# Optimization experiments

Measured on AMD Instinct MI355X. Metric: run time of the kernel, lower is better.

Reference implementation:

```python
"""Hybrid decoder residual block (macaron FFN / parallel gated token mixers / macaron FFN).

Per layer:
  x = x + 1/2 * SwiGLU_1(RMSNorm(x))
  h = RMSNorm(x)
  p = h @ W_in   (single combined projection, columns partitioned among the
                  short-conv channels [B | C | v_c] and the attention heads [q | k | v])
  conv branch : y_c = W_c_out( B * causal_depthwise_conv3( C * v_c ) )
  attn branch : y_a = W_a_out( SWA-GQA with sinks, window 128, QK-RMSNorm, NoPE )
  gates       : [g_c, g_a] = sigmoid(h @ W_g + b_g)   (per-channel, one per branch)
  x = x + W_out( g_c * y_c + g_a * y_a )
  x = x + 1/2 * SwiGLU_2(RMSNorm(x))

Inputs : x (BATCH, SEQ, D_MODEL) float32 plus per-layer weights stacked on a leading DEPTH axis.
Output : (BATCH, SEQ, D_MODEL).
"""
import jax, jax.numpy as jnp
from jax import lax

D_MODEL = 1024
BATCH = 32
SEQ = 2048
DEPTH = 1

CONV_WIDTH = D_MODEL
CONV_K = 3
N_Q_HEADS = 16
N_KV_HEADS = 2
HEAD_DIM = 64
ATTN_WIDTH = N_Q_HEADS * HEAD_DIM
KV_WIDTH = N_KV_HEADS * HEAD_DIM
GROUP = N_Q_HEADS // N_KV_HEADS
WINDOW = 128
BLOCK = 128
PROJ_WIDTH = 3 * CONV_WIDTH + ATTN_WIDTH + 2 * KV_WIDTH
D_FF = 2816
FFN_RESIDUAL = 0.5
N_BRANCHES = 2
EPS = 1e-6
NEG_INF = -1e30


def rms_norm(x, w):
    xf = x.astype(jnp.float32)
    y = xf * lax.rsqrt(jnp.mean(xf * xf, axis=-1, keepdims=True) + EPS)
    return (y * w.astype(jnp.float32)).astype(x.dtype)


def swiglu(x, w_gate, w_up, w_down):
    return (jax.nn.silu(x @ w_gate) * (x @ w_up)) @ w_down


def causal_depthwise_conv(z, w):
    S = z.shape[1]
    zp = jnp.pad(z, ((0, 0), (CONV_K - 1, 0), (0, 0)))
    y = zp[:, 0:S] * w[0]
    for k in range(1, CONV_K):
        y = y + zp[:, k:k + S] * w[k]
    return y


def sliding_window_attention(q, k, v, sinks):
    B, S = q.shape[0], q.shape[1]
    nb = S // BLOCK
    qb = q.reshape(B, nb, BLOCK, N_KV_HEADS, GROUP, HEAD_DIM)
    pad = jnp.zeros((B, BLOCK, N_KV_HEADS, HEAD_DIM), k.dtype)
    kp = jnp.concatenate([pad, k], axis=1).reshape(B, nb + 1, BLOCK, N_KV_HEADS, HEAD_DIM)
    vp = jnp.concatenate([pad, v], axis=1).reshape(B, nb + 1, BLOCK, N_KV_HEADS, HEAD_DIM)
    kb = jnp.concatenate([kp[:, :-1], kp[:, 1:]], axis=2)
    vb = jnp.concatenate([vp[:, :-1], vp[:, 1:]], axis=2)
    scale = HEAD_DIM ** -0.5
    scores = jnp.einsum('bnqhgd,bnkhd->bnhgqk', qb, kb).astype(jnp.float32) * scale
    qpos = jnp.arange(BLOCK)[:, None] + BLOCK
    kpos = jnp.arange(2 * BLOCK)[None, :]
    band = (kpos <= qpos) & (qpos - kpos < WINDOW)
    not_pad = (jnp.arange(nb)[:, None, None] > 0) | (kpos[None] >= BLOCK)
    mask = band[None] & not_pad
    scores = jnp.where(mask[None, :, None, None], scores, NEG_INF)
    sink = sinks.astype(jnp.float32).reshape(N_KV_HEADS, GROUP)[None, None, :, :, None, None]
    sink = jnp.broadcast_to(sink, scores.shape[:-1] + (1,))
    probs = jax.nn.softmax(jnp.concatenate([scores, sink], axis=-1), axis=-1)[..., :-1]
    out = jnp.einsum('bnhgqk,bnkhd->bnqhgd', probs.astype(v.dtype), vb)
    return out.reshape(B, S, ATTN_WIDTH)


def setup_inputs(seed: int = 0) -> dict:
    key = jax.random.key(seed)
    ks = jax.random.split(key, 24)
    L, D = DEPTH, D_MODEL

    def w(k, shape, fan_in):
        return jax.random.normal(k, shape, jnp.float32) * fan_in ** -0.5

    def gain(k, shape):
        return 1.0 + 0.05 * jax.random.normal(k, shape, jnp.float32)

    return {
        "x": jax.random.normal(ks[0], (BATCH, SEQ, D), jnp.float32),
        "ffn1_norm": gain(ks[1], (L, D)),
        "ffn1_w_gate": w(ks[2], (L, D, D_FF), D),
        "ffn1_w_up": w(ks[3], (L, D, D_FF), D),
        "ffn1_w_down": w(ks[4], (L, D_FF, D), D_FF),
        "mix_norm": gain(ks[5], (L, D)),
        "w_in": w(ks[6], (L, D, PROJ_WIDTH), D),
        "conv_w": w(ks[7], (L, CONV_K, CONV_WIDTH), CONV_K),
        "q_norm": gain(ks[8], (L, HEAD_DIM)),
        "k_norm": gain(ks[9], (L, HEAD_DIM)),
        "sinks": 0.5 * jax.random.normal(ks[10], (L, N_Q_HEADS), jnp.float32),
        "w_conv_out": w(ks[11], (L, CONV_WIDTH, D), CONV_WIDTH),
        "w_attn_out": w(ks[12], (L, ATTN_WIDTH, D), ATTN_WIDTH),
        "w_branch_gate": w(ks[13], (L, D, N_BRANCHES * D), D),
        "b_branch_gate": 0.02 * jax.random.normal(ks[14], (L, N_BRANCHES * D), jnp.float32),
        "w_out": w(ks[15], (L, D, D), D),
        "ffn2_norm": gain(ks[16], (L, D)),
        "ffn2_w_gate": w(ks[17], (L, D, D_FF), D),
        "ffn2_w_up": w(ks[18], (L, D, D_FF), D),
        "ffn2_w_down": w(ks[19], (L, D_FF, D), D_FF),
    }


def reference(x, ffn1_norm, ffn1_w_gate, ffn1_w_up, ffn1_w_down, mix_norm, w_in, conv_w,
              q_norm, k_norm, sinks, w_conv_out, w_attn_out, w_branch_gate, b_branch_gate,
              w_out, ffn2_norm, ffn2_w_gate, ffn2_w_up, ffn2_w_down):
    B, S = x.shape[0], x.shape[1]
    for l in range(DEPTH):
        x = x + FFN_RESIDUAL * swiglu(rms_norm(x, ffn1_norm[l]), ffn1_w_gate[l], ffn1_w_up[l], ffn1_w_down[l])

        h = rms_norm(x, mix_norm[l])
        p = h @ w_in[l]
        c0 = 3 * CONV_WIDTH
        gb, gc, vc = jnp.split(p[..., :c0], 3, axis=-1)
        q = p[..., c0:c0 + ATTN_WIDTH].reshape(B, S, N_Q_HEADS, HEAD_DIM)
        k = p[..., c0 + ATTN_WIDTH:c0 + ATTN_WIDTH + KV_WIDTH].reshape(B, S, N_KV_HEADS, HEAD_DIM)
        v = p[..., c0 + ATTN_WIDTH + KV_WIDTH:].reshape(B, S, N_KV_HEADS, HEAD_DIM)

        y_conv = (gb * causal_depthwise_conv(gc * vc, conv_w[l])) @ w_conv_out[l]

        q = rms_norm(q, q_norm[l])
        k = rms_norm(k, k_norm[l])
        y_attn = sliding_window_attention(q, k, v, sinks[l]) @ w_attn_out[l]

        g = jax.nn.sigmoid(h @ w_branch_gate[l] + b_branch_gate[l]).reshape(B, S, N_BRANCHES, D_MODEL)
        merged = g[:, :, 0] * y_conv + g[:, :, 1] * y_attn
        x = x + merged @ w_out[l]

        x = x + FFN_RESIDUAL * swiglu(rms_norm(x, ffn2_norm[l]), ffn2_w_gate[l], ffn2_w_up[l], ffn2_w_down[l])
    return x
```

## Files before the change

kernel.hip:

```cpp
#include <hip/hip_runtime.h>
#include <hip/hip_cooperative_groups.h>
#include <cstdio>
#include <cstdint>
namespace cg = cooperative_groups;

#ifndef MK_N_LAUNCHES
#define MK_N_LAUNCHES 1
#endif

#define LAS __attribute__((address_space(3)))
typedef unsigned short bf16_t;
typedef short bf16x8 __attribute__((ext_vector_type(8)));
typedef float f32x4 __attribute__((ext_vector_type(4)));
typedef float f32x16 __attribute__((ext_vector_type(16)));
typedef unsigned u32x4 __attribute__((ext_vector_type(4)));
typedef unsigned u32x2 __attribute__((ext_vector_type(2)));
typedef float f32x2_t __attribute__((ext_vector_type(2)));
typedef __bf16 bf16x2_t __attribute__((ext_vector_type(2)));

constexpr int M = 65536, D = 1024, FF = 2816, SEQ = 2048;
constexpr int NP = 6400;
constexpr int PC_C = 0, PC_VC = 1024, PC_B = 2048, PC_Q = 3072, PC_K = 4096, PC_V = 4224, PC_GC = 4352, PC_GA = 5376;
constexpr float EPS = 1e-6f;
constexpr float LOG2E = 1.4426950408889634f;

constexpr size_t MiB = 1u << 20;
constexpr size_t WS_W1 = 0;
constexpr size_t WS_W2 = 11 * MiB;
constexpr size_t WS_W3 = 17 * MiB;
constexpr size_t WS_W4 = 30 * MiB;
constexpr size_t WS_W5 = 34 * MiB;
constexpr size_t WS_W6 = 36 * MiB;
constexpr size_t WS_W7 = 47 * MiB;
constexpr size_t WS_PART1 = 53 * MiB;
constexpr size_t WS_PART2 = 57 * MiB;
constexpr size_t WS_XN = 64 * MiB;
constexpr size_t WS_P = 192 * MiB;
constexpr size_t WS_X2G = WS_P;
constexpr size_t WS_H = WS_P + 128 * MiB;
constexpr size_t WS_END = WS_P + 800 * MiB;

constexpr int RING_BYTES = 131072;
constexpr int LDS_BYTES = 147456;

__device__ __forceinline__ unsigned cvtpk(float lo, float hi) { f32x2_t v = {lo, hi}; bf16x2_t b = __builtin_convertvector(v, bf16x2_t); return __builtin_bit_cast(unsigned, b); }
__device__ __forceinline__ float bflo(unsigned w) { return __uint_as_float(w << 16); }
__device__ __forceinline__ float bfhi(unsigned w) { return __uint_as_float(w & 0xffff0000u); }
__device__ __forceinline__ float sigmoidf_(float z) { return __builtin_amdgcn_rcpf(1.f + __expf(-z)); }
__device__ __forceinline__ float rstd_from_parts(const float* p) {
    const f32x4 a = *(const f32x4*)p;
    return rsqrtf(((a.x + a.y) + (a.z + a.w)) * (1.0f / 1024.0f) + EPS);
}

namespace pg8 {
constexpr int BM = 256, BK = 64, HALF = 128, HTB = HALF * BK * 2, STAGE_BYTES = 8 * HTB, NXCD = 8, WGM = 8;
__host__ __device__ __forceinline__ int lds_byte(int r, int c) { const int st = (r >> 4) * 2 + (c >> 5), rr = r & 15, cc = c & 31, ob = rr * 64 + cc * 2; return st * 1024 + (ob ^ (((ob >> 9) & 1) << 5)); }
__host__ __device__ __forceinline__ void stage_rc(int b, int& R, int& C) { const int st = b / 1024, sb = b % 1024, swz = sb ^ (((sb >> 9) & 1) << 5); R = (st >> 1) * 16 + swz / 64; C = (st & 1) * 32 + (swz % 64) / 2; }
__host__ __device__ __forceinline__ int perm32(int rho) { const int n = rho >> 4, i = rho & 15; return 8 * (i >> 2) + 4 * n + (i & 3); }

struct Unit { int pm, pn; };
struct Gemm { const bf16_t* A; const bf16_t* Bt; int lda, N, K; };

struct StaticOrder {
    int nM, nN, nwg, G, c;
    __device__ void init(int Mr, int N, int G_, int c_) { nM = Mr / BM; nN = N / BM; nwg = nM * nN; G = G_; c = c_; }
    __device__ bool next(int i, Unit& u) const {
        const long L = (long)i * G + c; if (L >= nwg) return false;
        int wgid = (int)L; { const int q = nwg / NXCD, r = nwg % NXCD, xcd = wgid % NXCD, off = wgid / NXCD; wgid = (xcd < r ? xcd * (q + 1) : r * (q + 1) + (xcd - r) * q) + off; }
        const int nig = WGM * nN, gid = wgid / nig, fm = gid * WGM, gsz = (nM - fm) < WGM ? (nM - fm) : WGM;
        u.pm = fm + ((wgid % nig) % gsz); u.pn = (wgid % nig) / gsz; return true;
    }
};

typedef f32x4 Acc[2][2][4][2];

struct EpiSwiglu {
    static constexpr bool HAS_MID = false; static constexpr int MID_T = -1;
    bf16_t* H; const float* part;
    __device__ __forceinline__ void mid(Acc&, const Unit&, int, int, int, int) const {}
    __device__ __forceinline__ void operator()(const Acc& acc, const Unit& u, int wr, int wc, int fr, int fq) const {
        const int row0 = u.pm * BM + wr * 64 + fr, col0 = u.pn * HALF + wc * 32 + 8 * fq;
#pragma unroll
        for (int ai = 0; ai < 2; ++ai)
#pragma unroll
            for (int m = 0; m < 4; ++m) {
                const int row = row0 + ai * HALF + m * 16;
                const float rs = part ? rstd_from_parts(part + (size_t)row * 4) : 1.0f;
                float h[8];
#pragma unroll
                for (int n = 0; n < 2; ++n)
#pragma unroll
                    for (int i = 0; i < 4; ++i) { const float g = acc[ai][0][m][n][i] * rs, up = acc[ai][1][m][n][i] * rs; h[4 * n + i] = g * sigmoidf_(g) * up; }
                u32x4 w; w.x = cvtpk(h[0], h[1]); w.y = cvtpk(h[2], h[3]); w.z = cvtpk(h[4], h[5]); w.w = cvtpk(h[6], h[7]);
                *(u32x4*)(H + (size_t)row * FF + col0) = w;
            }
    }
};

template <int MODE> struct EpiResid {
    static constexpr bool HAS_MID = false; static constexpr int MID_T = -1;
    const float* basef; const bf16_t* baseb; float* outf; bf16_t* outb; float alpha; float* part; LAS float* red;
    __device__ __forceinline__ void mid(Acc&, const Unit&, int, int, int, int) const {}
    __device__ __forceinline__ void operator()(const Acc& acc, const Unit& u, int wr, int wc, int fr, int fq) const {
        const int row0 = u.pm * BM + wr * 64 + fr, col0 = u.pn * BM + wc * 32 + 8 * fq;
#pragma unroll
        for (int ai = 0; ai < 2; ++ai)
#pragma unroll
            for (int m = 0; m < 4; ++m) {
                const int row = row0 + ai * HALF + m * 16; float ss = 0.f;
#pragma unroll
                for (int bj = 0; bj < 2; ++bj) {
                    const size_t off = (size_t)row * D + col0 + bj * HALF;
                    f32x4 b0, b1;
                    if (MODE == 0) { b0 = *(const f32x4*)(basef + off); b1 = *(const f32x4*)(basef + off + 4); }
                    else { const u32x4 w = *(const u32x4*)(baseb + off); b0 = (f32x4){bflo(w.x), bfhi(w.x), bflo(w.y), bfhi(w.y)}; b1 = (f32x4){bflo(w.z), bfhi(w.z), bflo(w.w), bfhi(w.w)}; }
                    const f32x4 v0 = b0 + acc[ai][bj][m][0] * alpha, v1 = b1 + acc[ai][bj][m][1] * alpha;
                    if (MODE == 2) { *(f32x4*)(outf + off) = v0; *(f32x4*)(outf + off + 4) = v1; }
                    else {
                        ss += (v0.x * v0.x + v0.y * v0.y) + (v0.z * v0.z + v0.w * v0.w) + (v1.x * v1.x + v1.y * v1.y) + (v1.z * v1.z + v1.w * v1.w);
                        u32x4 w; w.x = cvtpk(v0.x, v0.y); w.y = cvtpk(v0.z, v0.w); w.z = cvtpk(v1.x, v1.y); w.w = cvtpk(v1.z, v1.w); *(u32x4*)(outb + off) = w;
                    }
                }
                if (MODE != 2) { ss += __shfl_xor(ss, 16); ss += __shfl_xor(ss, 32); if (fq == 0) red[(ai * HALF + wr * 64 + m * 16 + fr) * 4 + wc] = ss; }
            }
        if (MODE != 2) {
            asm volatile("s_waitcnt lgkmcnt(0)" ::: "memory"); __builtin_amdgcn_s_barrier(); asm volatile("" ::: "memory");
            const int t = threadIdx.x;
            if (t < 256) { const f32x4 r = *(const LAS f32x4*)(red + t * 4); part[(size_t)(u.pm * BM + t) * 4 + u.pn] = (r.x + r.y) + (r.z + r.w); }
            asm volatile("s_waitcnt lgkmcnt(0)" ::: "memory"); __builtin_amdgcn_s_barrier(); asm volatile("" ::: "memory");
        }
    }
};

struct EpiProj {
    static constexpr bool HAS_MID = false; static constexpr int MID_T = -1;
    bf16_t* P; const float* part; const float* bias;
    __device__ __forceinline__ void mid(Acc&, const Unit&, int, int, int, int) const {}
    __device__ __forceinline__ void operator()(const Acc& acc, const Unit& u, int wr, int wc, int fr, int fq) const {
        const int row0 = u.pm * BM + wr * 64 + fr, col0 = u.pn * BM + wc * 32 + 8 * fq; const bool gate = u.pn >= 17;
        f32x4 bv[2][2];
#pragma unroll
        for (int bj = 0; bj < 2; ++bj)
#pragma unroll
            for (int n = 0; n < 2; ++n) bv[bj][n] = gate ? *(const f32x4*)(bias + (col0 - PC_GC) + bj * HALF + 4 * n) : (f32x4){0.f, 0.f, 0.f, 0.f};
#pragma unroll
        for (int ai = 0; ai < 2; ++ai)
#pragma unroll
            for (int m = 0; m < 4; ++m) {
                const int row = row0 + ai * HALF + m * 16; const float rs = rstd_from_parts(part + (size_t)row * 4);
#pragma unroll
                for (int bj = 0; bj < 2; ++bj) {
                    f32x4 v0 = acc[ai][bj][m][0] * rs + bv[bj][0], v1 = acc[ai][bj][m][1] * rs + bv[bj][1];
                    if (gate) { v0.x = sigmoidf_(v0.x); v0.y = sigmoidf_(v0.y); v0.z = sigmoidf_(v0.z); v0.w = sigmoidf_(v0.w); v1.x = sigmoidf_(v1.x); v1.y = sigmoidf_(v1.y); v1.z = sigmoidf_(v1.z); v1.w = sigmoidf_(v1.w); }
                    u32x4 w; w.x = cvtpk(v0.x, v0.y); w.y = cvtpk(v0.z, v0.w); w.z = cvtpk(v1.x, v1.y); w.w = cvtpk(v1.z, v1.w);
                    *(u32x4*)(P + (size_t)row * NP + col0 + bj * HALF) = w;
                }
            }
    }
};

struct EpiMix {
    static constexpr bool HAS_MID = true; static constexpr int MID_T = 16;
    const bf16_t* P; bf16_t* out;
    __device__ __forceinline__ void mid(Acc& acc, const Unit& u, int wr, int wc, int fr, int fq) const {
        int row0 = u.pm * BM + wr * 64 + fr; const int col0 = u.pn * BM + wc * 32 + 8 * fq;
        asm volatile("" : "+v"(row0));
#pragma unroll
        for (int ai = 0; ai < 2; ++ai)
#pragma unroll
            for (int m = 0; m < 4; ++m) {
                const int row = row0 + ai * HALF + m * 16;
#pragma unroll
                for (int bj = 0; bj < 2; ++bj) {
                    const bf16_t* pr = P + (size_t)row * NP + col0 + bj * HALF;
                    const u32x4 gc = *(const u32x4*)(pr + PC_GC), ga = *(const u32x4*)(pr + PC_GA);
                    f32x4 r0, r1;
                    r0.x = bflo(gc.x) * __builtin_amdgcn_rcpf(fmaxf(bflo(ga.x), 1e-30f)); r0.y = bfhi(gc.x) * __builtin_amdgcn_rcpf(fmaxf(bfhi(ga.x), 1e-30f));
                    r0.z = bflo(gc.y) * __builtin_amdgcn_rcpf(fmaxf(bflo(ga.y), 1e-30f)); r0.w = bfhi(gc.y) * __builtin_amdgcn_rcpf(fmaxf(bfhi(ga.y), 1e-30f));
                    r1.x = bflo(gc.z) * __builtin_amdgcn_rcpf(fmaxf(bflo(ga.z), 1e-30f)); r1.y = bfhi(gc.z) * __builtin_amdgcn_rcpf(fmaxf(bfhi(ga.z), 1e-30f));
                    r1.z = bflo(gc.w) * __builtin_amdgcn_rcpf(fmaxf(bflo(ga.w), 1e-30f)); r1.w = bfhi(gc.w) * __builtin_amdgcn_rcpf(fmaxf(bfhi(ga.w), 1e-30f));
                    acc[ai][bj][m][0] *= r0; acc[ai][bj][m][1] *= r1;
                }
                if (m & 1) asm volatile("" ::: "memory");
            }
    }
    __device__ __forceinline__ void operator()(const Acc& acc, const Unit& u, int wr, int wc, int fr, int fq) const {
        const int row0 = u.pm * BM + wr * 64 + fr, col0 = u.pn * BM + wc * 32 + 8 * fq;
#pragma unroll
        for (int ai = 0; ai < 2; ++ai)
#pragma unroll
            for (int m = 0; m < 4; ++m) {
                const int row = row0 + ai * HALF + m * 16;
#pragma unroll
                for (int bj = 0; bj < 2; ++bj) {
                    const u32x4 ga = *(const u32x4*)(P + (size_t)row * NP + col0 + bj * HALF + PC_GA);
                    f32x4 g0, g1;
                    g0.x = fmaxf(bflo(ga.x), 1e-30f); g0.y = fmaxf(bfhi(ga.x), 1e-30f); g0.z = fmaxf(bflo(ga.y), 1e-30f); g0.w = fmaxf(bfhi(ga.y), 1e-30f);
                    g1.x = fmaxf(bflo(ga.z), 1e-30f); g1.y = fmaxf(bfhi(ga.z), 1e-30f); g1.z = fmaxf(bflo(ga.w), 1e-30f); g1.w = fmaxf(bfhi(ga.w), 1e-30f);
                    const f32x4 v0 = acc[ai][bj][m][0] * g0, v1 = acc[ai][bj][m][1] * g1;
                    u32x4 w; w.x = cvtpk(v0.x, v0.y); w.y = cvtpk(v0.z, v0.w); w.z = cvtpk(v1.x, v1.y); w.w = cvtpk(v1.z, v1.w);
                    *(u32x4*)(out + (size_t)row * D + col0 + bj * HALF) = w;
                }
            }
    }
};

template <class Epi>
__device__ __forceinline__ void gemm_phase(LAS unsigned char* lds, const Gemm g, const StaticOrder& S, const Epi& E) {
    const int tid = threadIdx.x, wid = __builtin_amdgcn_readfirstlane(tid >> 6), lane = tid & 63, wr = wid >> 2, wc = wid & 3, fr = lane & 15, fq = lane >> 4;
    const int K = g.K, nt = K / BK, lda = g.lda;
    unsigned voffA[2], voffB[2];
#pragma unroll
    for (int i = 0; i < 2; ++i) { int R, C; stage_rc(tid * 16 + i * 8192, R, C); const int Rb = (R & ~31) + perm32(R & 31);
        voffA[i] = (unsigned)(R * lda + C) * 2u; voffB[i] = (unsigned)(Rb * K + C) * 2u; }
    const size_t kstep = (size_t)(BK * 2);
    const size_t hstepA = (size_t)HALF * lda * 2, hstepB = (size_t)HALF * K * 2;
    const size_t tstepA = 2 * hstepA, tstepB = 2 * hstepB;
    const unsigned ldsw = (unsigned)wid * 1024u;
    const int aoff = lds_byte(wr * 64 + fr, fq * 8), boff = lds_byte(wc * 32 + fr, fq * 8);
#define PG8_SA(b, h) (((b) * 2 + (h)) * HTB)
#define PG8_SB(b, h) ((4 + (b) * 2 + (h)) * HTB)
#define PG8_STAGE(bufoff, gbase, voff) do { _Pragma("unroll") for (int _i = 0; _i < 2; ++_i) \
        __builtin_amdgcn_global_load_lds((const unsigned*)((const char*)(gbase) + (voff)[_i]), (LAS unsigned*)(lds + (bufoff) + ldsw + _i * 8192), 16, 0, 0); } while (0)
#define PG8_LDA(dst, b, h) do { _Pragma("unroll") for (int m = 0; m < 4; ++m) _Pragma("unroll") for (int k = 0; k < 2; ++k) dst[m][k] = *(const LAS bf16x8*)(lds + PG8_SA(b, h) + aoff + m * 2048 + k * 1024); } while (0)
#define PG8_LDB(dst, b, h) do { _Pragma("unroll") for (int n = 0; n < 2; ++n) _Pragma("unroll") for (int k = 0; k < 2; ++k) dst[n][k] = *(const LAS bf16x8*)(lds + PG8_SB(b, h) + boff + n * 2048 + k * 1024); } while (0)
#define PG8_MMA(ai, bj, At, Bt) do { __builtin_amdgcn_s_setprio(1); _Pragma("unroll") for (int m = 0; m < 4; ++m) _Pragma("unroll") for (int n = 0; n < 2; ++n) _Pragma("unroll") for (int k = 0; k < 2; ++k) \
        acc[ai][bj][m][n] = __builtin_amdgcn_mfma_f32_16x16x32_bf16(Bt[n][k], At[m][k], acc[ai][bj][m][n], 0, 0, 0); __builtin_amdgcn_s_setprio(0); } while (0)
#define PG8_WAIT_V(n) asm volatile("s_waitcnt vmcnt(" #n ")" ::: "memory")
#define PG8_WAIT_L(n) asm volatile("s_waitcnt lgkmcnt(" #n ")" ::: "memory")
#define PG8_BAR __builtin_amdgcn_s_barrier()
#define PG8_SCHED __builtin_amdgcn_sched_barrier(0)
    Unit cur, nxt; int ui = 0;
    if (!S.next(0, cur)) return;
    Acc acc;
#pragma unroll
    for (int a = 0; a < 2; ++a)
#pragma unroll
        for (int b = 0; b < 2; ++b)
#pragma unroll
            for (int m = 0; m < 4; ++m)
#pragma unroll
                for (int n = 0; n < 2; ++n) acc[a][b][m][n] = (f32x4){0.f, 0.f, 0.f, 0.f};
    bf16x8 At[4][2], B0[2][2], B1[2][2];
    const char* cA = (const char*)g.A + (size_t)cur.pm * tstepA; const char* cB = (const char*)g.Bt + (size_t)cur.pn * tstepB;
    PG8_STAGE(PG8_SB(0, 0), cB, voffB); PG8_STAGE(PG8_SB(0, 1), cB + hstepB, voffB); PG8_STAGE(PG8_SA(0, 0), cA, voffA); PG8_STAGE(PG8_SA(0, 1), cA + hstepA, voffA);
    if (wr == 1) PG8_BAR;
    PG8_WAIT_V(2); PG8_BAR;
    PG8_STAGE(PG8_SB(1, 0), cB + kstep, voffB); PG8_STAGE(PG8_SA(1, 0), cA + kstep, voffA); PG8_STAGE(PG8_SB(1, 1), cB + hstepB + kstep, voffB);
    PG8_WAIT_V(6); PG8_BAR;
    for (;;) {
        const bool has_next = S.next(ui + 1, nxt);
        const char* nA = has_next ? (const char*)g.A + (size_t)nxt.pm * tstepA : cA; const char* nB = has_next ? (const char*)g.Bt + (size_t)nxt.pn * tstepB : cB;
        for (int t = 0; t < nt; t += 2) {
            if constexpr (Epi::HAS_MID) { if (t == Epi::MID_T) { E.mid(acc, cur, wr, wc, fr, fq); PG8_SCHED; } }
            const bool last = (t == nt - 2);
            const char* a1 = cA + (size_t)(t + 1) * kstep;
            const char* a2 = last ? nA : cA + (size_t)(t + 2) * kstep; const char* b2 = last ? nB : cB + (size_t)(t + 2) * kstep;
            const char* a3 = a2 + kstep; const char* b3 = b2 + kstep;
            PG8_LDB(B0, 0, 0); PG8_LDB(B1, 0, 1); PG8_SCHED; PG8_LDA(At, 0, 0); PG8_STAGE(PG8_SA(1, 1), a1 + hstepA, voffA);
            PG8_WAIT_V(8); PG8_WAIT_L(0); PG8_BAR; PG8_MMA(0, 0, At, B0); PG8_MMA(0, 1, At, B1); PG8_BAR; PG8_SCHED;
            PG8_LDA(At, 0, 1); PG8_STAGE(PG8_SB(0, 0), b2, voffB); PG8_STAGE(PG8_SB(0, 1), b2 + hstepB, voffB); PG8_STAGE(PG8_SA(0, 0), a2, voffA);
            PG8_WAIT_V(8); PG8_WAIT_L(0); PG8_BAR; PG8_MMA(1, 0, At, B0); PG8_MMA(1, 1, At, B1); PG8_BAR; PG8_SCHED;
            PG8_LDB(B0, 1, 0); PG8_LDB(B1, 1, 1); PG8_SCHED; PG8_LDA(At, 1, 0); PG8_STAGE(PG8_SA(0, 1), a2 + hstepA, voffA);
            PG8_WAIT_V(8); PG8_WAIT_L(0); PG8_BAR; PG8_MMA(0, 0, At, B0); PG8_MMA(0, 1, At, B1); PG8_BAR; PG8_SCHED;
            PG8_LDA(At, 1, 1); PG8_STAGE(PG8_SB(1, 0), b3, voffB); PG8_STAGE(PG8_SB(1, 1), b3 + hstepB, voffB); PG8_STAGE(PG8_SA(1, 0), a3, voffA);
            PG8_WAIT_V(8); PG8_WAIT_L(0); PG8_BAR; PG8_MMA(1, 0, At, B0); PG8_MMA(1, 1, At, B1); PG8_BAR; PG8_SCHED;
        }
        if (wr == 0) PG8_BAR;
        E(acc, cur, wr, wc, fr, fq);
        if (!has_next) break;
#pragma unroll
        for (int a = 0; a < 2; ++a)
#pragma unroll
            for (int b = 0; b < 2; ++b)
#pragma unroll
                for (int m = 0; m < 4; ++m)
#pragma unroll
                    for (int n = 0; n < 2; ++n) acc[a][b][m][n] = (f32x4){0.f, 0.f, 0.f, 0.f};
        cur = nxt; cA = nA; cB = nB; ++ui;
        if (wr == 1) PG8_BAR;
    }
    PG8_WAIT_V(0);
    PG8_BAR;
#undef PG8_SA
#undef PG8_SB
#undef PG8_STAGE
#undef PG8_LDA
#undef PG8_LDB
#undef PG8_MMA
#undef PG8_WAIT_V
#undef PG8_WAIT_L
#undef PG8_BAR
#undef PG8_SCHED
}
}

__device__ __forceinline__ float wave_sum(float v) {
#pragma unroll
    for (int o = 1; o < 64; o <<= 1) v += __shfl_xor(v, o);
    return v;
}
__device__ __forceinline__ void p0_transpose_item(const float* W, int N, bf16_t* WT, int ldk, int koff, int drow0, int k0, int n0, LAS float* scr, int lane, const float* ksc = nullptr) {
#pragma unroll 8
    for (int i = 0; i < 32; ++i) { const int kk = 2 * i + (lane >> 5); const float sc = ksc ? ksc[k0 + kk] : 1.0f; scr[kk * 33 + (lane & 31)] = W[(size_t)(k0 + kk) * N + n0 + (lane & 31)] * sc; }
    asm volatile("s_waitcnt lgkmcnt(0)" ::: "memory");
    const int c = lane & 7;
#pragma unroll
    for (int j = 0; j < 4; ++j) { const int n = (lane >> 3) + 8 * j; const LAS float* s = scr + (8 * c) * 33 + n;
        u32x4 o; o.x = cvtpk(s[0 * 33], s[1 * 33]); o.y = cvtpk(s[2 * 33], s[3 * 33]); o.z = cvtpk(s[4 * 33], s[5 * 33]); o.w = cvtpk(s[6 * 33], s[7 * 33]);
        *(u32x4*)(WT + (size_t)(drow0 + n) * ldk + koff + k0 + 8 * c) = o; }
    asm volatile("s_waitcnt lgkmcnt(0)" ::: "memory");
}

namespace att {
constexpr int KPB = 144;
constexpr int VP = 260;
constexpr int LDS_K = 0, LDS_V = 36864, LDS_WS = 70144, LDS_OST = 72192, LDS_END = 104960;
__device__ __forceinline__ int crow(int r, int hi) { return (r & 3) + 8 * (r >> 2) + 4 * hi; }

__device__ __forceinline__ void attn_unit(LAS unsigned char* lds, bf16_t* P, const float* qn_w, const float* kn_w, const float* sinks, int unit, int tid, int wid, int lane) {
    const int hk = unit & 1, n = (unit >> 1) & 15, b = unit >> 5;
    const int T0 = n * 128; const size_t rowbase = (size_t)b * SEQ;
    {
        const int kk = tid >> 1, half = tid & 1; const int kp = T0 - 128 + kk;
        u32x4 kr[4], vr[4];
        if (kp >= 0) { const bf16_t* pr = P + (rowbase + kp) * NP + PC_K + hk * 64 + half * 32;
#pragma unroll
            for (int i = 0; i < 4; ++i) { kr[i] = *(const u32x4*)(pr + 8 * i); vr[i] = *(const u32x4*)(pr + 128 + 8 * i); } }
        else {
#pragma unroll
            for (int i = 0; i < 4; ++i) { kr[i] = (u32x4){0u, 0u, 0u, 0u}; vr[i] = (u32x4){0u, 0u, 0u, 0u}; } }
        float ss = 0.f;
#pragma unroll
        for (int i = 0; i < 4; ++i)
#pragma unroll
            for (int e = 0; e < 4; ++e) { const float a = bflo(kr[i][e]), c = bfhi(kr[i][e]); ss += a * a + c * c; }
        ss += __shfl_xor(ss, 1);
        const float rs = rsqrtf(ss * (1.0f / 64.0f) + EPS);
#pragma unroll
        for (int i = 0; i < 4; ++i) {
            const f32x4 w0 = *(const f32x4*)(kn_w + half * 32 + 8 * i), w1 = *(const f32x4*)(kn_w + half * 32 + 8 * i + 4);
            u32x4 o;
            o.x = cvtpk(bflo(kr[i].x) * rs * w0.x, bfhi(kr[i].x) * rs * w0.y); o.y = cvtpk(bflo(kr[i].y) * rs * w0.z, bfhi(kr[i].y) * rs * w0.w);
            o.z = cvtpk(bflo(kr[i].z) * rs * w1.x, bfhi(kr[i].z) * rs * w1.y); o.w = cvtpk(bflo(kr[i].w) * rs * w1.z, bfhi(kr[i].w) * rs * w1.w);
            *(LAS u32x4*)(lds + LDS_K + kk * KPB + half * 64 + 16 * i) = o;
        }
#pragma unroll
        for (int i = 0; i < 4; ++i)
#pragma unroll
            for (int e = 0; e < 8; ++e) {
                const unsigned short val = (unsigned short)((vr[i][e >> 1] >> (16 * (e & 1))) & 0xffffu);
                *(LAS unsigned short*)(lds + LDS_V + ((half * 32 + 8 * i + e) * VP + kk) * 2) = val;
            }
    }
    __syncthreads();
    const int h = hk * 8 + wid, r32 = lane & 31, hi = lane >> 5;
    const float sink2 = sinks[h] * LOG2E;
    LAS float* wsf = (LAS float*)(lds + LDS_WS) + wid * 64;
    LAS bf16_t* stg = (LAS bf16_t*)(lds + LDS_OST) + wid * 2048;
    const float NEG = -1e30f;
#pragma unroll 1
    for (int j = 0; j < 4; ++j) {
        bf16_t* qp = P + (rowbase + T0 + 32 * j + r32) * NP + PC_Q + h * 64;
        u32x4 qraw[4]; float ss = 0.f;
#pragma unroll
        for (int d0 = 0; d0 < 4; ++d0) { qraw[d0] = *(const u32x4*)(qp + 16 * d0 + 8 * hi);
#pragma unroll
            for (int e = 0; e < 4; ++e) { const float a = bflo(qraw[d0][e]), c = bfhi(qraw[d0][e]); ss += a * a + c * c; } }
        ss += __shfl_xor(ss, 32);
        const float rs = rsqrtf(ss * (1.0f / 64.0f) + EPS) * (0.125f * LOG2E);
        bf16x8 qr[4];
#pragma unroll
        for (int d0 = 0; d0 < 4; ++d0) {
            const f32x4 w0 = *(const f32x4*)(qn_w + 16 * d0 + 8 * hi), w1 = *(const f32x4*)(qn_w + 16 * d0 + 8 * hi + 4);
            u32x4 o;
            o.x = cvtpk(bflo(qraw[d0].x) * rs * w0.x, bfhi(qraw[d0].x) * rs * w0.y); o.y = cvtpk(bflo(qraw[d0].y) * rs * w0.z, bfhi(qraw[d0].y) * rs * w0.w);
            o.z = cvtpk(bflo(qraw[d0].z) * rs * w1.x, bfhi(qraw[d0].z) * rs * w1.y); o.w = cvtpk(bflo(qraw[d0].w) * rs * w1.z, bfhi(qraw[d0].w) * rs * w1.w);
            qr[d0] = __builtin_bit_cast(bf16x8, o);
        }
        f32x16 S[5];
#pragma unroll
        for (int c = 0; c < 5; ++c) {
            f32x16 p;
#pragma unroll
            for (int r = 0; r < 16; ++r) p[r] = 0.f;
#pragma unroll
            for (int d0 = 0; d0 < 4; ++d0) {
                const bf16x8 kf = *(const LAS bf16x8*)(lds + LDS_K + (32 * (j + c) + r32) * KPB + (16 * d0 + 8 * hi) * 2);
                p = __builtin_amdgcn_mfma_f32_32x32x16_bf16(kf, qr[d0], p, 0, 0, 0);
            }
            S[c] = p;
        }
#pragma unroll
        for (int r = 0; r < 16; ++r) { const int kl = crow(r, hi); if (!(kl > r32)) S[0][r] = NEG; if (!(kl <= r32)) S[4][r] = NEG; }
        if (n == 0) {
#pragma unroll
            for (int c = 0; c < 5; ++c) if (j + c < 4) {
#pragma unroll
                for (int r = 0; r < 16; ++r) S[c][r] = NEG; }
        }
        float mx = sink2;
#pragma unroll
        for (int c = 0; c < 5; ++c)
#pragma unroll
            for (int r = 0; r < 16; ++r) mx = fmaxf(mx, S[c][r]);
        mx = fmaxf(mx, __shfl_xor(mx, 32));
        float l = 0.f;
#pragma unroll
        for (int c = 0; c < 5; ++c)
#pragma unroll
            for (int r = 0; r < 16; ++r) { const float p = __builtin_amdgcn_exp2f(S[c][r] - mx); S[c][r] = p; l += p; }
        l += __shfl_xor(l, 32);
        l += __builtin_amdgcn_exp2f(sink2 - mx);
        f32x16 o0, o1;
#pragma unroll
        for (int r = 0; r < 16; ++r) { o0[r] = 0.f; o1[r] = 0.f; }
#pragma unroll
        for (int c = 0; c < 5; ++c)
#pragma unroll
            for (int s = 0; s < 2; ++s) {
                u32x4 pw; pw.x = cvtpk(S[c][8 * s + 0], S[c][8 * s + 1]); pw.y = cvtpk(S[c][8 * s + 2], S[c][8 * s + 3]); pw.z = cvtpk(S[c][8 * s + 4], S[c][8 * s + 5]); pw.w = cvtpk(S[c][8 * s + 6], S[c][8 * s + 7]);
                const bf16x8 pa = __builtin_bit_cast(bf16x8, pw);
                const int kv0 = 32 * (j + c) + 16 * s + 4 * hi;
                { const LAS unsigned char* va = lds + LDS_V + (r32 * VP + kv0) * 2;
                  const u32x2 lo = *(const LAS u32x2*)va, hh = *(const LAS u32x2*)(va + 16);
                  const u32x4 vb = {lo.x, lo.y, hh.x, hh.y};
                  o0 = __builtin_amdgcn_mfma_f32_32x32x16_bf16(pa, __builtin_bit_cast(bf16x8, vb), o0, 0, 0, 0); }
                { const LAS unsigned char* va = lds + LDS_V + ((32 + r32) * VP + kv0) * 2;
                  const u32x2 lo = *(const LAS u32x2*)va, hh = *(const LAS u32x2*)(va + 16);
                  const u32x4 vb = {lo.x, lo.y, hh.x, hh.y};
                  o1 = __builtin_amdgcn_mfma_f32_32x32x16_bf16(pa, __builtin_bit_cast(bf16x8, vb), o1, 0, 0, 0); }
            }
        if (hi == 0) wsf[r32] = __builtin_amdgcn_rcpf(l);
        asm volatile("s_waitcnt lgkmcnt(0)" ::: "memory");
#pragma unroll
        for (int r = 0; r < 16; ++r) { const int orow = crow(r, hi); const float rl = wsf[orow];
            stg[orow * 64 + r32] = (bf16_t)(cvtpk(o0[r] * rl, 0.f) & 0xffffu); stg[orow * 64 + 32 + r32] = (bf16_t)(cvtpk(o1[r] * rl, 0.f) & 0xffffu); }
        asm volatile("s_waitcnt lgkmcnt(0)" ::: "memory");
#pragma unroll
        for (int i = 0; i < 4; ++i) { const int row = i * 8 + (lane >> 3), ch = lane & 7; const u32x4 v = *(const LAS u32x4*)(stg + row * 64 + ch * 8);
            *(u32x4*)(P + (rowbase + T0 + 32 * j + row) * NP + PC_Q + h * 64 + ch * 8) = v; }
        asm volatile("s_waitcnt lgkmcnt(0)" ::: "memory");
    }
    __syncthreads();
}
}

__device__ __forceinline__ void conv_pass(bf16_t* P, const float* cw, int gtid, int nthreads) {
    for (int it = gtid; it < (M / 16) * 128; it += nthreads) {
        const int c8 = (it & 127) * 8; const size_t r0 = (size_t)(it >> 7) * 16; const int t0 = (int)(r0 & (SEQ - 1));
        float w0[8], w1[8], w2[8], z1[8], z2[8];
        { const f32x4 a = *(const f32x4*)(cw + c8), b = *(const f32x4*)(cw + c8 + 4); w0[0] = a.x; w0[1] = a.y; w0[2] = a.z; w0[3] = a.w; w0[4] = b.x; w0[5] = b.y; w0[6] = b.z; w0[7] = b.w; }
        { const f32x4 a = *(const f32x4*)(cw + D + c8), b = *(const f32x4*)(cw + D + c8 + 4); w1[0] = a.x; w1[1] = a.y; w1[2] = a.z; w1[3] = a.w; w1[4] = b.x; w1[5] = b.y; w1[6] = b.z; w1[7] = b.w; }
        { const f32x4 a = *(const f32x4*)(cw + 2 * D + c8), b = *(const f32x4*)(cw + 2 * D + c8 + 4); w2[0] = a.x; w2[1] = a.y; w2[2] = a.z; w2[3] = a.w; w2[4] = b.x; w2[5] = b.y; w2[6] = b.z; w2[7] = b.w; }
        if (t0 == 0) {
#pragma unroll
            for (int e = 0; e < 8; ++e) { z1[e] = 0.f; z2[e] = 0.f; }
        } else {
            const bf16_t* pa = P + (r0 - 2) * NP + c8; const bf16_t* pb = P + (r0 - 1) * NP + c8;
            const u32x4 ca = *(const u32x4*)(pa + PC_C), va = *(const u32x4*)(pa + PC_VC), cb = *(const u32x4*)(pb + PC_C), vb = *(const u32x4*)(pb + PC_VC);
#pragma unroll
            for (int e = 0; e < 4; ++e) { z2[2 * e] = bflo(ca[e]) * bflo(va[e]); z2[2 * e + 1] = bfhi(ca[e]) * bfhi(va[e]); z1[2 * e] = bflo(cb[e]) * bflo(vb[e]); z1[2 * e + 1] = bfhi(cb[e]) * bfhi(vb[e]); }
        }
#pragma unroll 4
        for (int rr = 0; rr < 16; ++rr) {
            bf16_t* pr = P + (r0 + rr) * NP + c8;
            const u32x4 cc = *(const u32x4*)(pr + PC_C), vv = *(const u32x4*)(pr + PC_VC), bb = *(const u32x4*)(pr + PC_B);
            float z0[8], y[8];
#pragma unroll
            for (int e = 0; e < 4; ++e) { z0[2 * e] = bflo(cc[e]) * bflo(vv[e]); z0[2 * e + 1] = bfhi(cc[e]) * bfhi(vv[e]); }
#pragma unroll
            for (int e = 0; e < 8; ++e) y[e] = w0[e] * z2[e] + w1[e] * z1[e] + w2[e] * z0[e];
            u32x4 o;
#pragma unroll
            for (int e = 0; e < 4; ++e) o[e] = cvtpk(bflo(bb[e]) * y[2 * e], bfhi(bb[e]) * y[2 * e + 1]);
            *(u32x4*)(pr + PC_B) = o;
#pragma unroll
            for (int e = 0; e < 8; ++e) { z2[e] = z1[e]; z1[e] = z0[e]; }
        }
    }
}

struct Args { const float* in[20]; float* out; unsigned char* ws; int ph_lo, ph_hi; };
enum { I_X = 0, I_N1, I_WG1, I_WU1, I_WD1, I_NM, I_WIN, I_CONVW, I_QN, I_KN, I_SINK, I_WCO, I_WAO, I_WBG, I_BBG, I_WOUT, I_N2, I_WG2, I_WU2, I_WD2 };

__global__ void __launch_bounds__(512, 2) fwd(Args a) {
    extern __shared__ __attribute__((aligned(16))) unsigned char lds_raw[];
    LAS unsigned char* lds = (LAS unsigned char*)lds_raw;
    const int tid = threadIdx.x, lane = tid & 63, wave = __builtin_amdgcn_readfirstlane(tid >> 6);
    const int G = gridDim.x, bx = blockIdx.x;
    const int vcu = (G % 8 == 0) ? (bx % 8) * (G / 8) + bx / 8 : bx;
    unsigned char* ws = a.ws;
    bf16_t* W1 = (bf16_t*)(ws + WS_W1); bf16_t* W2 = (bf16_t*)(ws + WS_W2); bf16_t* W3 = (bf16_t*)(ws + WS_W3); bf16_t* W4 = (bf16_t*)(ws + WS_W4);
    bf16_t* W5 = (bf16_t*)(ws + WS_W5); bf16_t* W6 = (bf16_t*)(ws + WS_W6); bf16_t* W7 = (bf16_t*)(ws + WS_W7);
    float* PART1 = (float*)(ws + WS_PART1); float* PART2 = (float*)(ws + WS_PART2);
    bf16_t* XN = (bf16_t*)(ws + WS_XN); bf16_t* P = (bf16_t*)(ws + WS_P); bf16_t* X2G = (bf16_t*)(ws + WS_X2G); bf16_t* HB = (bf16_t*)(ws + WS_H);
    const int lo = a.ph_lo, hi = a.ph_hi;
#ifndef PH_MASK
#define PH_MASK 0x1ff
#endif
#define IN(k) (((PH_MASK >> (k)) & 1) && lo <= (k) && (k) < hi)
#if MK_N_LAUNCHES == 1
#define SEAM(k) do { if (IN(k) && IN((k) + 1)) cg::this_grid().sync(); } while (0)
#else
#define SEAM(k) do { } while (0)
#endif

    if (IN(0)) {
        LAS float* scr = (LAS float*)(lds + wave * 16384);
        const int gw = vcu * 8 + wave, NGW = G * 8;
        constexpr int NB_FF = FF / 32, IT_GU = 16 * NB_FF, IT_DN = (FF / 64) * 32, IT_IN = 16 * 136, IT_BG = 16 * 64, IT_SQ = 16 * 32;
        constexpr int NITEMS = 4 * IT_GU + 2 * IT_DN + IT_IN + IT_BG + 3 * IT_SQ;
        for (int it = gw; it < NITEMS; it += NGW) {
            int r = it;
            if (r < 4 * IT_GU) {
                const int which = r / IT_GU; r -= which * IT_GU; const int kb = r / NB_FF, nb = r % NB_FF, n0 = nb * 32;
                const float* W = a.in[which == 0 ? I_WG1 : which == 1 ? I_WU1 : which == 2 ? I_WG2 : I_WU2];
                p0_transpose_item(W, FF, (which < 2) ? W1 : W6, D, 0, 256 * (n0 >> 7) + 128 * (which & 1) + (n0 & 127), kb * 64, n0, scr, lane, (which < 2) ? nullptr : a.in[I_N2]); continue; }
            r -= 4 * IT_GU;
            if (r < 2 * IT_DN) { const int which = r / IT_DN; r -= which * IT_DN; const int kb = r / 32, nb = r % 32;
                p0_transpose_item(a.in[which ? I_WD2 : I_WD1], D, which ? W7 : W2, FF, 0, nb * 32, kb * 64, nb * 32, scr, lane); continue; }
            r -= 2 * IT_DN;
            if (r < IT_IN) { const int kb = r / 136, nb = r % 136, n0 = nb * 32;
                const int dr = n0 < 1024 ? n0 + 2048 : (n0 < 3072 ? n0 - 1024 : n0);
                p0_transpose_item(a.in[I_WIN], 4352, W3, D, 0, dr, kb * 64, n0, scr, lane, a.in[I_NM]); continue; }
            r -= IT_IN;
            if (r < IT_BG) { const int kb = r / 64, nb = r % 64; p0_transpose_item(a.in[I_WBG], 2048, W3, D, 0, PC_GC + nb * 32, kb * 64, nb * 32, scr, lane, a.in[I_NM]); continue; }
            r -= IT_BG;
            { const int which = r / IT_SQ; r -= which * IT_SQ; const int kb = r / 32, nb = r % 32;
              if (which == 0) p0_transpose_item(a.in[I_WCO], D, W4, 2048, 0, nb * 32, kb * 64, nb * 32, scr, lane);
              else if (which == 1) p0_transpose_item(a.in[I_WAO], D, W4, 2048, 1024, nb * 32, kb * 64, nb * 32, scr, lane);
              else p0_transpose_item(a.in[I_WOUT], D, W5, D, 0, nb * 32, kb * 64, nb * 32, scr, lane); }
        }
        const float* x = a.in[I_X]; const float* g1 = a.in[I_N1];
        f32x4 gv[4];
#pragma unroll
        for (int j = 0; j < 4; ++j) gv[j] = ((const f32x4*)g1)[64 * j + lane];
        for (int m = gw; m < M; m += NGW) {
            const f32x4* xr = (const f32x4*)(x + (size_t)m * D) + lane;
            f32x4 v[4]; float s = 0.f;
#pragma unroll
            for (int j = 0; j < 4; ++j) { v[j] = xr[64 * j]; s += (v[j].x * v[j].x + v[j].y * v[j].y) + (v[j].z * v[j].z + v[j].w * v[j].w); }
            const float rstd = rsqrtf(wave_sum(s) * (1.f / D) + EPS);
            u32x2* o8 = (u32x2*)(XN + (size_t)m * D) + lane;
#pragma unroll
            for (int j = 0; j < 4; ++j) { u32x2 o; o.x = cvtpk(v[j].x * rstd * gv[j].x, v[j].y * rstd * gv[j].y); o.y = cvtpk(v[j].z * rstd * gv[j].z, v[j].w * rstd * gv[j].w); o8[64 * j] = o; }
        }
        asm volatile("s_waitcnt vmcnt(0) lgkmcnt(0)" ::: "memory"); __syncthreads();
    }
    SEAM(0);
    if (IN(1)) { pg8::Gemm g{XN, W1, D, 2 * FF, D}; pg8::StaticOrder S; S.init(M, 2 * FF, G, bx); pg8::EpiSwiglu E{HB, nullptr}; pg8::gemm_phase(lds, g, S, E); }
    SEAM(1);
    LAS float* red = (LAS float*)(lds + RING_BYTES);
    if (IN(2)) { pg8::Gemm g{HB, W2, FF, D, FF}; pg8::StaticOrder S; S.init(M, D, G, bx); pg8::EpiResid<0> E{a.in[I_X], nullptr, nullptr, XN, 0.5f, PART1, red}; pg8::gemm_phase(lds, g, S, E); }
    SEAM(2);
    if (IN(3)) { pg8::Gemm g{XN, W3, D, NP, D}; pg8::StaticOrder S; S.init(M, NP, G, bx); pg8::EpiProj E{P, PART1, a.in[I_BBG]}; pg8::gemm_phase(lds, g, S, E); }
    SEAM(3);
    if (IN(4)) {
        conv_pass(P, a.in[I_CONVW], vcu * 512 + tid, G * 512);
        for (int unit = vcu; unit < 1024; unit += G) att::attn_unit(lds, P, a.in[I_QN], a.in[I_KN], a.in[I_SINK], unit, tid, wave, lane);
        asm volatile("s_waitcnt vmcnt(0) lgkmcnt(0)" ::: "memory"); __syncthreads();
    }
    SEAM(4);
    bf16_t* MG = (bf16_t*)a.out;
    if (IN(5)) { pg8::Gemm g{P + PC_B, W4, NP, D, 2048}; pg8::StaticOrder S; S.init(M, D, G, bx); pg8::EpiMix E{P, MG}; pg8::gemm_phase(lds, g, S, E); }
    SEAM(5);
    if (IN(6)) { pg8::Gemm g{MG, W5, D, D, D}; pg8::StaticOrder S; S.init(M, D, G, bx); pg8::EpiResid<1> E{nullptr, XN, nullptr, X2G, 1.0f, PART2, red}; pg8::gemm_phase(lds, g, S, E); }
    SEAM(6);
    if (IN(7)) { pg8::Gemm g{X2G, W6, D, 2 * FF, D}; pg8::StaticOrder S; S.init(M, 2 * FF, G, bx); pg8::EpiSwiglu E{HB, PART2}; pg8::gemm_phase(lds, g, S, E); }
    SEAM(7);
    if (IN(8)) { pg8::Gemm g{HB, W7, FF, D, FF}; pg8::StaticOrder S; S.init(M, D, G, bx); pg8::EpiResid<2> E{nullptr, X2G, a.out, nullptr, 0.5f, nullptr, red}; pg8::gemm_phase(lds, g, S, E); }
#undef IN
#undef SEAM
}

extern "C" void kernel_launch(void* const* d_in, const int* in_sizes, int n_in, void* d_out, int out_size, void* d_ws, size_t ws_size, hipStream_t stream) {
    static int grid = 0;
    if (grid == 0) {
        if (n_in != 20 || in_sizes[0] != M * D || out_size != M * D || ws_size < WS_END) { fprintf(stderr, "kernel_launch: unexpected shapes (n_in %d, in0 %d, out %d, ws %zu < %zu)\n", n_in, n_in > 0 ? in_sizes[0] : -1, out_size, ws_size, (size_t)WS_END); grid = -1; return; }
        int dev = 0, cus = 0, per_cu = 0;
        hipGetDevice(&dev); hipDeviceGetAttribute(&cus, hipDeviceAttributeMultiprocessorCount, dev);
        if (hipFuncSetAttribute((const void*)fwd, hipFuncAttributeMaxDynamicSharedMemorySize, LDS_BYTES) != hipSuccess) { fprintf(stderr, "kernel_launch: hipFuncSetAttribute failed\n"); grid = -1; return; }
        hipOccupancyMaxActiveBlocksPerMultiprocessor(&per_cu, (const void*)fwd, 512, LDS_BYTES);
        (void)hipGetLastError();
        if (per_cu < 1) per_cu = 1;
        grid = cus * 1;
        fprintf(stderr, "kernel_launch: cus %d per_cu %d grid %d\n", cus, per_cu, grid);
    }
    if (grid < 0) return;
    Args a{};
    for (int i = 0; i < 20; ++i) a.in[i] = (const float*)d_in[i];
    a.out = (float*)d_out; a.ws = (unsigned char*)d_ws;
#if MK_N_LAUNCHES == 1
    a.ph_lo = 0; a.ph_hi = 9;
    void* args[] = {&a};
    hipError_t e = hipLaunchCooperativeKernel((const void*)fwd, dim3(grid), dim3(512), args, LDS_BYTES, stream);
    if (e != hipSuccess) fprintf(stderr, "cooperative launch failed: %s (grid %d)\n", hipGetErrorString(e), grid);
#else
    for (int p = 0; p < 9; ++p) { a.ph_lo = p; a.ph_hi = p + 1; hipLaunchKernelGGL(fwd, dim3(grid), dim3(512), LDS_BYTES, stream, a); }
#endif
}
```

Baseline: 3.758 ms.

## Software-pipeline attention K/V and Q loads across units; batch RMSNorm rows

The attention unit is split into K/V load, K/V LDS write and compute, so the next unit's K/V global loads are issued before the current unit's attention compute runs. Inside compute, the Q rows for the next 32-row chunk are prefetched while the current one is processed. The phase-0 RMSNorm now handles four rows per wave so the loads and shuffle reductions overlap. The aim is to hide global-memory latency, at the cost of more live registers, which could lower occupancy.

```diff
diff --git a/kernel.hip b/kernel.hip
--- a/kernel.hip
+++ b/kernel.hip
@@ -318,55 +318,64 @@
 constexpr int LDS_K = 0, LDS_V = 36864, LDS_WS = 70144, LDS_OST = 72192, LDS_END = 104960;
 __device__ __forceinline__ int crow(int r, int hi) { return (r & 3) + 8 * (r >> 2) + 4 * hi; }
 
-__device__ __forceinline__ void attn_unit(LAS unsigned char* lds, bf16_t* P, const float* qn_w, const float* kn_w, const float* sinks, int unit, int tid, int wid, int lane) {
+struct KVRegs { u32x4 kr[4], vr[4]; };
+__device__ __forceinline__ void kv_load(KVRegs& R, const bf16_t* P, int unit, int tid) {
+    const int hk = unit & 1, n = (unit >> 1) & 15, b = unit >> 5;
+    const int kk = tid >> 1, half = tid & 1; const int kp = n * 128 - 128 + kk;
+    if (kp >= 0) { const bf16_t* pr = P + ((size_t)b * SEQ + kp) * NP + PC_K + hk * 64 + half * 32;
+#pragma unroll
+        for (int i = 0; i < 4; ++i) { R.kr[i] = *(const u32x4*)(pr + 8 * i); R.vr[i] = *(const u32x4*)(pr + 128 + 8 * i); } }
+    else {
+#pragma unroll
+        for (int i = 0; i < 4; ++i) { R.kr[i] = (u32x4){0u, 0u, 0u, 0u}; R.vr[i] = (u32x4){0u, 0u, 0u, 0u}; } }
+}
+__device__ __forceinline__ void kv_write(const KVRegs& R, LAS unsigned char* lds, const float* kn_w, int tid) {
+    const int kk = tid >> 1, half = tid & 1;
+    float ss = 0.f;
+#pragma unroll
+    for (int i = 0; i < 4; ++i)
+#pragma unroll
+        for (int e = 0; e < 4; ++e) { const float a = bflo(R.kr[i][e]), c = bfhi(R.kr[i][e]); ss += a * a + c * c; }
+    ss += __shfl_xor(ss, 1);
+    const float rs = rsqrtf(ss * (1.0f / 64.0f) + EPS);
+#pragma unroll
+    for (int i = 0; i < 4; ++i) {
+        const f32x4 w0 = *(const f32x4*)(kn_w + half * 32 + 8 * i), w1 = *(const f32x4*)(kn_w + half * 32 + 8 * i + 4);
+        u32x4 o;
+        o.x = cvtpk(bflo(R.kr[i].x) * rs * w0.x, bfhi(R.kr[i].x) * rs * w0.y); o.y = cvtpk(bflo(R.kr[i].y) * rs * w0.z, bfhi(R.kr[i].y) * rs * w0.w);
+        o.z = cvtpk(bflo(R.kr[i].z) * rs * w1.x, bfhi(R.kr[i].z) * rs * w1.y); o.w = cvtpk(bflo(R.kr[i].w) * rs * w1.z, bfhi(R.kr[i].w) * rs * w1.w);
+        *(LAS u32x4*)(lds + LDS_K + kk * KPB + half * 64 + 16 * i) = o;
+    }
+#pragma unroll
+    for (int i = 0; i < 4; ++i)
+#pragma unroll
+        for (int e = 0; e < 8; ++e) {
+            const unsigned short val = (unsigned short)((R.vr[i][e >> 1] >> (16 * (e & 1))) & 0xffffu);
+            *(LAS unsigned short*)(lds + LDS_V + ((half * 32 + 8 * i + e) * VP + kk) * 2) = val;
+        }
+}
+__device__ __forceinline__ void attn_compute(LAS unsigned char* lds, bf16_t* P, const float* qn_w, const float* sinks, int unit, int wid, int lane) {
     const int hk = unit & 1, n = (unit >> 1) & 15, b = unit >> 5;
     const int T0 = n * 128; const size_t rowbase = (size_t)b * SEQ;
-    {
-        const int kk = tid >> 1, half = tid & 1; const int kp = T0 - 128 + kk;
-        u32x4 kr[4], vr[4];
-        if (kp >= 0) { const bf16_t* pr = P + (rowbase + kp) * NP + PC_K + hk * 64 + half * 32;
-#pragma unroll
-            for (int i = 0; i < 4; ++i) { kr[i] = *(const u32x4*)(pr + 8 * i); vr[i] = *(const u32x4*)(pr + 128 + 8 * i); } }
-        else {
-#pragma unroll
-            for (int i = 0; i < 4; ++i) { kr[i] = (u32x4){0u, 0u, 0u, 0u}; vr[i] = (u32x4){0u, 0u, 0u, 0u}; } }
-        float ss = 0.f;
-#pragma unroll
-        for (int i = 0; i < 4; ++i)
-#pragma unroll
-            for (int e = 0; e < 4; ++e) { const float a = bflo(kr[i][e]), c = bfhi(kr[i][e]); ss += a * a + c * c; }
-        ss += __shfl_xor(ss, 1);
-        const float rs = rsqrtf(ss * (1.0f / 64.0f) + EPS);
-#pragma unroll
-        for (int i = 0; i < 4; ++i) {
-            const f32x4 w0 = *(const f32x4*)(kn_w + half * 32 + 8 * i), w1 = *(const f32x4*)(kn_w + half * 32 + 8 * i + 4);
-            u32x4 o;
-            o.x = cvtpk(bflo(kr[i].x) * rs * w0.x, bfhi(kr[i].x) * rs * w0.y); o.y = cvtpk(bflo(kr[i].y) * rs * w0.z, bfhi(kr[i].y) * rs * w0.w);
-            o.z = cvtpk(bflo(kr[i].z) * rs * w1.x, bfhi(kr[i].z) * rs * w1.y); o.w = cvtpk(bflo(kr[i].w) * rs * w1.z, bfhi(kr[i].w) * rs * w1.w);
-            *(LAS u32x4*)(lds + LDS_K + kk * KPB + half * 64 + 16 * i) = o;
-        }
-#pragma unroll
-        for (int i = 0; i < 4; ++i)
-#pragma unroll
-            for (int e = 0; e < 8; ++e) {
-                const unsigned short val = (unsigned short)((vr[i][e >> 1] >> (16 * (e & 1))) & 0xffffu);
-                *(LAS unsigned short*)(lds + LDS_V + ((half * 32 + 8 * i + e) * VP + kk) * 2) = val;
-            }
-    }
-    __syncthreads();
     const int h = hk * 8 + wid, r32 = lane & 31, hi = lane >> 5;
     const float sink2 = sinks[h] * LOG2E;
     LAS float* wsf = (LAS float*)(lds + LDS_WS) + wid * 64;
     LAS bf16_t* stg = (LAS bf16_t*)(lds + LDS_OST) + wid * 2048;
     const float NEG = -1e30f;
+    u32x4 qnext[4];
+    { const bf16_t* qp = P + (rowbase + T0 + r32) * NP + PC_Q + h * 64;
+#pragma unroll
+      for (int d0 = 0; d0 < 4; ++d0) qnext[d0] = *(const u32x4*)(qp + 16 * d0 + 8 * hi); }
 #pragma unroll 1
     for (int j = 0; j < 4; ++j) {
-        bf16_t* qp = P + (rowbase + T0 + 32 * j + r32) * NP + PC_Q + h * 64;
         u32x4 qraw[4]; float ss = 0.f;
 #pragma unroll
-        for (int d0 = 0; d0 < 4; ++d0) { qraw[d0] = *(const u32x4*)(qp + 16 * d0 + 8 * hi);
+        for (int d0 = 0; d0 < 4; ++d0) { qraw[d0] = qnext[d0];
 #pragma unroll
             for (int e = 0; e < 4; ++e) { const float a = bflo(qraw[d0][e]), c = bfhi(qraw[d0][e]); ss += a * a + c * c; } }
+        if (j < 3) { const bf16_t* qp = P + (rowbase + T0 + 32 * (j + 1) + r32) * NP + PC_Q + h * 64;
+#pragma unroll
+            for (int d0 = 0; d0 < 4; ++d0) qnext[d0] = *(const u32x4*)(qp + 16 * d0 + 8 * hi); }
         ss += __shfl_xor(ss, 32);
         const float rs = rsqrtf(ss * (1.0f / 64.0f) + EPS) * (0.125f * LOG2E);
         bf16x8 qr[4];
@@ -442,7 +451,6 @@
             *(u32x4*)(P + (rowbase + T0 + 32 * j + row) * NP + PC_Q + h * 64 + ch * 8) = v; }
         asm volatile("s_waitcnt lgkmcnt(0)" ::: "memory");
     }
-    __syncthreads();
 }
 }
 
@@ -536,15 +544,26 @@
         f32x4 gv[4];
 #pragma unroll
         for (int j = 0; j < 4; ++j) gv[j] = ((const f32x4*)g1)[64 * j + lane];
-        for (int m = gw; m < M; m += NGW) {
-            const f32x4* xr = (const f32x4*)(x + (size_t)m * D) + lane;
-            f32x4 v[4]; float s = 0.f;
-#pragma unroll
-            for (int j = 0; j < 4; ++j) { v[j] = xr[64 * j]; s += (v[j].x * v[j].x + v[j].y * v[j].y) + (v[j].z * v[j].z + v[j].w * v[j].w); }
-            const float rstd = rsqrtf(wave_sum(s) * (1.f / D) + EPS);
-            u32x2* o8 = (u32x2*)(XN + (size_t)m * D) + lane;
-#pragma unroll
-            for (int j = 0; j < 4; ++j) { u32x2 o; o.x = cvtpk(v[j].x * rstd * gv[j].x, v[j].y * rstd * gv[j].y); o.y = cvtpk(v[j].z * rstd * gv[j].z, v[j].w * rstd * gv[j].w); o8[64 * j] = o; }
+        for (int m0 = gw * 4; m0 < M; m0 += NGW * 4) {
+            f32x4 v[4][4]; float sq[4];
+#pragma unroll
+            for (int r = 0; r < 4; ++r) { const f32x4* xr = (const f32x4*)(x + (size_t)(m0 + r) * D) + lane;
+#pragma unroll
+                for (int j = 0; j < 4; ++j) v[r][j] = xr[64 * j]; }
+#pragma unroll
+            for (int r = 0; r < 4; ++r) { float s = 0.f;
+#pragma unroll
+                for (int j = 0; j < 4; ++j) s += (v[r][j].x * v[r][j].x + v[r][j].y * v[r][j].y) + (v[r][j].z * v[r][j].z + v[r][j].w * v[r][j].w);
+                sq[r] = s; }
+#pragma unroll
+            for (int o = 1; o < 64; o <<= 1) {
+#pragma unroll
+                for (int r = 0; r < 4; ++r) sq[r] += __shfl_xor(sq[r], o); }
+#pragma unroll
+            for (int r = 0; r < 4; ++r) { const float rstd = rsqrtf(sq[r] * (1.f / D) + EPS);
+                u32x2* o8 = (u32x2*)(XN + (size_t)(m0 + r) * D) + lane;
+#pragma unroll
+                for (int j = 0; j < 4; ++j) { u32x2 o; o.x = cvtpk(v[r][j].x * rstd * gv[j].x, v[r][j].y * rstd * gv[j].y); o.y = cvtpk(v[r][j].z * rstd * gv[j].z, v[r][j].w * rstd * gv[j].w); o8[64 * j] = o; } }
         }
         asm volatile("s_waitcnt vmcnt(0) lgkmcnt(0)" ::: "memory"); __syncthreads();
     }
@@ -558,7 +577,17 @@
     SEAM(3);
     if (IN(4)) {
         conv_pass(P, a.in[I_CONVW], vcu * 512 + tid, G * 512);
-        for (int unit = vcu; unit < 1024; unit += G) att::attn_unit(lds, P, a.in[I_QN], a.in[I_KN], a.in[I_SINK], unit, tid, wave, lane);
+        {
+            att::KVRegs R; int unit = vcu;
+            if (unit < 1024) att::kv_load(R, P, unit, tid);
+            for (; unit < 1024; unit += G) {
+                att::kv_write(R, lds, a.in[I_KN], tid);
+                __syncthreads();
+                if (unit + G < 1024) att::kv_load(R, P, unit + G, tid);
+                att::attn_compute(lds, P, a.in[I_QN], a.in[I_SINK], unit, wave, lane);
+                __syncthreads();
+            }
+        }
         asm volatile("s_waitcnt vmcnt(0) lgkmcnt(0)" ::: "memory"); __syncthreads();
     }
     SEAM(4);
```

Result: no change. 3.746 ms (-0.3%).
